# Kernel tuning notes

Hardware: AMD Instinct MI355X
Metric: run time of the kernel (lower is better)

The kernel has to match this reference:

```python
import jax
import jax.numpy as jnp
from jax import lax

D_MODEL = 1024
BATCH = 16
SEQ = 256
DEPTH = 2
DEC_BATCH = 2
DEC_SEQ = 2048
PAST_LEN = 256

GRID_W = 64
HEAD_DIM = 64
NA_HEADS = 6
NA_WIN_ROWS = 8
NA_WIN_COLS = 16
ML_HEADS = 4
ML_CHUNK = 64
GQA_HEADS = 6
GQA_KV_HEADS = 2
Q_BLOCK = 128
ROPE_THETA = 10000.0
N_EXPERTS = 16
EC_CAPACITY = 2
EXPERT_HIDDEN = 2816
NORM_EPS = 1e-6
NA_W = NA_HEADS * HEAD_DIM
ML_W = ML_HEADS * HEAD_DIM
GQA_W = GQA_HEADS * HEAD_DIM
GQA_KV_W = GQA_KV_HEADS * HEAD_DIM
MIX_W = NA_W + ML_W + GQA_W
N_GATES = 4 * ML_HEADS
PROJ_SIZES = (NA_W, NA_W, NA_W, ML_W, ML_W, ML_W, ML_W, N_GATES, GQA_W, GQA_KV_W, GQA_KV_W)
PROJ_W = 3 * NA_W + 4 * ML_W + N_GATES + GQA_W + 2 * GQA_KV_W
DEEPNORM_ALPHA = (2 * DEPTH) ** 0.25
DEEPNORM_BETA = (8 * DEPTH) ** -0.25
ATTN_SCALE = HEAD_DIM ** -0.5
F32 = jnp.float32


def layer_norm(x, g, b):
    xf = x.astype(F32)
    mu = jnp.mean(xf, -1, keepdims=True)
    var = jnp.mean(jnp.square(xf - mu), -1, keepdims=True)
    return ((xf - mu) * lax.rsqrt(var + NORM_EPS) * g + b).astype(x.dtype)


def rms_norm(x, g):
    xf = x.astype(F32)
    return (xf * lax.rsqrt(jnp.mean(xf * xf, -1, keepdims=True) + NORM_EPS) * g).astype(x.dtype)


def adaln_modulation(cond, ada_w, ada_b):
    m = jax.nn.silu(cond) @ ada_w + ada_b
    return jnp.split(m, 6, axis=-1)


def modulate(x, shift, scale):
    return x * (1.0 + scale[:, None, :]) + shift[:, None, :]


def heads(a):
    return a.reshape(*a.shape[:-1], a.shape[-1] // HEAD_DIM, HEAD_DIM)


def split_projection(z):
    parts, start = [], 0
    for size in PROJ_SIZES:
        parts.append(z[..., start:start + size])
        start += size
    return parts


def axial_rope(n_tokens):
    t = jnp.arange(n_tokens)
    row = (t // GRID_W).astype(F32)
    col = (t % GRID_W).astype(F32)
    half = HEAD_DIM // 2
    inv = ROPE_THETA ** (-jnp.arange(0, half, 2, dtype=F32) / half)
    ang_r = row[:, None] * inv
    ang_c = col[:, None] * inv
    ang = jnp.concatenate([ang_r, ang_r, ang_c, ang_c], -1)
    return jnp.cos(ang), jnp.sin(ang)


def rotate_half(x):
    x1, x2 = jnp.split(x, 2, -1)
    return jnp.concatenate([-x2, x1], -1)


def apply_axial_rope(x, cos, sin):
    xf = x.astype(F32)
    xr, xc = jnp.split(xf, 2, -1)
    rot = jnp.concatenate([rotate_half(xr), rotate_half(xc)], -1)
    return (xf * cos[:, None, :] + rot * sin[:, None, :]).astype(x.dtype)


def dense_attention(q, k, v):
    B, S, Hq, d = q.shape
    Hk = k.shape[2]
    qg = q.reshape(B, S, Hk, Hq // Hk, d)
    s = jnp.einsum('bqhgd,bkhd->bhgqk', qg, k).astype(F32) * ATTN_SCALE
    p = jax.nn.softmax(s, -1).astype(v.dtype)
    o = jnp.einsum('bhgqk,bkhd->bqhgd', p, v)
    return o.reshape(B, S, Hq * d)


def neighbourhood_attention(q, k, v, rpb, ctx_k, ctx_v):
    B, L, H, d = q.shape
    rows = L // GRID_W
    kr = min(NA_WIN_ROWS, rows)
    kc = NA_WIN_COLS
    r = jnp.arange(rows)
    row_start = jnp.clip(r - kr // 2, 0, rows - kr)
    row_idx = row_start[:, None] + jnp.arange(kr)
    cq = jnp.arange(GRID_W)
    col_start = jnp.clip(cq - kc // 2, 0, GRID_W - kc)
    ck = jnp.arange(GRID_W)
    in_win = (ck[None, :] >= col_start[:, None]) & (ck[None, :] < col_start[:, None] + kc)
    dr = row_idx - r[:, None]
    dc = jnp.clip(ck[None, :] - cq[:, None], -(kc - 1), kc - 1)
    bias = rpb[:, dr[:, None, :, None] + NA_WIN_ROWS - 1, dc[None, :, None, :] + NA_WIN_COLS - 1]
    bias = jnp.transpose(bias, (1, 2, 0, 3, 4)).astype(F32)
    qg = q.reshape(B, rows, GRID_W, H, d)
    kg = k.reshape(B, rows, GRID_W, H, d)[:, row_idx]
    vg = v.reshape(B, rows, GRID_W, H, d)[:, row_idx]
    s_loc = jnp.einsum('brwhd,brjkhd->brwhjk', qg, kg).astype(F32) * ATTN_SCALE + bias[None]
    s_loc = jnp.where(in_win[None, None, :, None, None, :], s_loc, -jnp.inf)
    s_ctx = jnp.einsum('brwhd,bphd->brwhp', qg, ctx_k).astype(F32) * ATTN_SCALE
    n_loc = kr * GRID_W
    s = jnp.concatenate([s_loc.reshape(B, rows, GRID_W, H, n_loc), s_ctx], -1)
    p = jax.nn.softmax(s, -1).astype(v.dtype)
    p_loc = p[..., :n_loc].reshape(B, rows, GRID_W, H, kr, GRID_W)
    p_ctx = p[..., n_loc:]
    o = jnp.einsum('brwhjk,brjkhd->brwhd', p_loc, vg) + jnp.einsum('brwhp,bphd->brwhd', p_ctx, ctx_v)
    return o.reshape(B, L, H * d)


def gqa_latent(q, k, v, ctx_k, ctx_v):
    B, L, Hq, d = q.shape
    Hk = k.shape[2]
    keys = jnp.concatenate([ctx_k, k], 1)
    vals = jnp.concatenate([ctx_v, v], 1)
    qb = q.reshape(B, L // Q_BLOCK, Q_BLOCK, Hk, Hq // Hk, d).transpose(1, 0, 2, 3, 4, 5)

    def block(qi):
        s = jnp.einsum('bqhgd,bkhd->bhgqk', qi, keys).astype(F32) * ATTN_SCALE
        p = jax.nn.softmax(s, -1).astype(vals.dtype)
        return jnp.einsum('bhgqk,bkhd->bqhgd', p, vals)

    o = lax.map(block, qb)
    return o.transpose(1, 0, 2, 3, 4, 5).reshape(B, L, Hq * d)


def mlstm_chunked(q, k, v, log_i, log_f, c0, n0, m0):
    B, H, L, d = q.shape
    T = ML_CHUNK
    nc = L // T

    def to_chunks(a):
        return jnp.moveaxis(a.reshape(B, H, nc, T, *a.shape[3:]), 2, 0)

    xs = tuple(to_chunks(a) for a in (q, k, v, log_i, log_f))
    causal = jnp.tril(jnp.ones((T, T), bool))

    def step(carry, inp):
        c, n, m = carry
        qc, kc, vc, ic, fc = inp
        b = jnp.cumsum(fc, -1)
        dmat = b[..., :, None] - b[..., None, :] + ic[..., None, :]
        dmat = jnp.where(causal, dmat, -jnp.inf)
        m_inter = b + m[..., None]
        m_j = jnp.maximum(m_inter, jnp.max(dmat, -1))
        w = jnp.exp(dmat - m_j[..., None])
        decay = jnp.exp(m_inter - m_j)
        qk = jnp.einsum('bhjd,bhsd->bhjs', qc, kc) * w
        num = decay[..., None] * jnp.einsum('bhjk,bhkv->bhjv', qc, c) + jnp.einsum('bhjs,bhsv->bhjv', qk, vc)
        den = decay * jnp.einsum('bhjk,bhk->bhj', qc, n) + jnp.sum(qk, -1)
        h = num / jnp.maximum(jnp.abs(den), jnp.exp(-m_j))[..., None]
        b_last = b[..., -1]
        g = b_last[..., None] - b + ic
        m_new = jnp.maximum(b_last + m, jnp.max(g, -1))
        ws = jnp.exp(g - m_new[..., None])
        d_last = jnp.exp(b_last + m - m_new)
        c_new = d_last[..., None, None] * c + jnp.einsum('bhs,bhsk,bhsv->bhkv', ws, kc, vc)
        n_new = d_last[..., None] * n + jnp.einsum('bhs,bhsk->bhk', ws, kc)
        return (c_new, n_new, m_new), h

    (c, n, m), h = lax.scan(step, (c0, n0, m0), xs)
    h = jnp.moveaxis(h, 0, 2).reshape(B, H, L, d)
    return h, c, n, m


def mlstm_mix(ml, norm_g, c0, n0, m0):
    q, k, v, o, g = ml
    gi_f, gf_f, gi_b, gf_b = [jnp.swapaxes(a, 1, 2) for a in jnp.split(g.astype(F32), 4, -1)]
    c0, n0, m0 = c0.astype(F32), n0.astype(F32), m0.astype(F32)
    h_f, cf, nf, mf = mlstm_chunked(q, k, v, gi_f, jax.nn.log_sigmoid(gf_f), c0[:, 0], n0[:, 0], m0[:, 0])
    flip = lambda a: jnp.flip(a, 2)
    h_b, cb, nb, mb = mlstm_chunked(flip(q), flip(k), flip(v), flip(gi_b), jax.nn.log_sigmoid(flip(gf_b)),
                                    c0[:, 1], n0[:, 1], m0[:, 1])
    h = h_f + flip(h_b)
    mu = jnp.mean(h, -1, keepdims=True)
    var = jnp.mean(jnp.square(h - mu), -1, keepdims=True)
    h = (h - mu) * lax.rsqrt(var + NORM_EPS)
    B, H, L, d = h.shape
    h = jnp.swapaxes(h, 1, 2).reshape(B, L, H * d) * norm_g
    out = (h * jax.nn.sigmoid(o.astype(F32))).astype(o.dtype)
    return out, (jnp.stack([cf, cb], 1), jnp.stack([nf, nb], 1), jnp.stack([mf, mb], 1))


def mixer_inputs(h, w_in, b_gate, qk_norm_g):
    z = h @ w_in
    na_q, na_k, na_v, ml_q, ml_k, ml_v, ml_o, ml_g, gq_q, gq_k, gq_v = split_projection(z)
    to_bhld = lambda a: jnp.swapaxes(heads(a), 1, 2).astype(F32)
    na = (heads(na_q), heads(na_k), heads(na_v))
    ml = (to_bhld(ml_q), to_bhld(ml_k) * ATTN_SCALE, to_bhld(ml_v), ml_o, ml_g + b_gate)
    gq = (rms_norm(heads(gq_q), qk_norm_g[0]), rms_norm(heads(gq_k), qk_norm_g[1]), heads(gq_v))
    return na, ml, gq


def context_mixers(h, w_in, b_gate, qk_norm_g, ml_norm_g):
    na, ml, gq = mixer_inputs(h, w_in, b_gate, qk_norm_g)
    B = h.shape[0]
    zc = jnp.zeros((B, 2, ML_HEADS, HEAD_DIM, HEAD_DIM), F32)
    zn = jnp.zeros((B, 2, ML_HEADS, HEAD_DIM), F32)
    zm = jnp.zeros((B, 2, ML_HEADS), F32)
    out_a = dense_attention(*na)
    out_b, (sc, sn, sm) = mlstm_mix(ml, ml_norm_g, zc, zn, zm)
    out_c = dense_attention(*gq)
    mixed = jnp.concatenate([out_a, out_b, out_c], -1)
    return mixed, (na[1], na[2], gq[1], gq[2], sc, sn, sm)


def latent_mixers(h, w_in, b_gate, qk_norm_g, ml_norm_g, rpb, ck_a, cv_a, ck_c, cv_c, sc, sn, sm):
    na, ml, gq = mixer_inputs(h, w_in, b_gate, qk_norm_g)
    out_a = neighbourhood_attention(na[0], na[1], na[2], rpb, ck_a, cv_a)
    out_b, _ = mlstm_mix(ml, ml_norm_g, sc, sn, sm)
    cos, sin = axial_rope(h.shape[1])
    out_c = gqa_latent(apply_axial_rope(gq[0], cos, sin), apply_axial_rope(gq[1], cos, sin), gq[2], ck_c, cv_c)
    return jnp.concatenate([out_a, out_b, out_c], -1)


def expert_choice_ffn(x, router_w, w_gate, w_up, w_down):
    n = x.shape[0]
    cap = EC_CAPACITY * n // N_EXPERTS
    aff = jax.nn.softmax((x @ router_w).astype(F32), -1)
    g, idx = lax.top_k(aff.T, cap)
    xe = x[idx]
    hid = jax.nn.silu(jnp.einsum('ecd,edf->ecf', xe, w_gate)) * jnp.einsum('ecd,edf->ecf', xe, w_up)
# ... rest of the reference not shown
```

## Files before the change

### kernel.hip

```cpp
#ifndef EMU
#include <hip/hip_runtime.h>
#define DEV __device__ __forceinline__
#else
#define DEV static inline __attribute__((always_inline))
#endif
#include <stdint.h>
#include <stddef.h>

#ifndef CFG_D
#define CFG_D 1024
#define CFG_BATCH 16
#define CFG_SEQ 256
#define CFG_DEC_BATCH 2
#define CFG_DEC_SEQ 2048
#define CFG_PAST 256
#define CFG_EH 2816
#endif
constexpr int D = CFG_D, BATCH = CFG_BATCH, SEQ = CFG_SEQ, DEC_BATCH = CFG_DEC_BATCH, DEC_SEQ = CFG_DEC_SEQ, PAST = CFG_PAST, EH = CFG_EH;
constexpr int DEPTH = 2, HD = 64, NAH = 6, MLH = 4, GQH = 6, GQKV = 2, NEXP = 16, GRIDW = 64;
constexpr int NP = BATCH * SEQ, NS = DEC_BATCH * DEC_SEQ, NT = NP + NS, NCOND = 1 + DEC_BATCH;
constexpr int PROJ_W = 2832, MIXW = 1024;
constexpr int CAP_P = SEQ / 8, CAP_S = DEC_SEQ / 8, SLOTS = BATCH * CAP_P + DEC_BATCH * CAP_S;
constexpr int ROWS = DEC_SEQ / GRIDW, KR = ROWS < 8 ? ROWS : 8, KC = 16;
constexpr int NCH_P = SEQ / 64, NCH_S = DEC_SEQ / 64;
// ... 157 lines not shown
DEV int get_tid() { int t = threadIdx.x; asm volatile("" : "+v"(t)); return t; }
#endif
struct UnitIter { int i, end, step; };
DEV UnitIter unit_iter(int NU) {
    const int G = (int)gridDim.x, b = (int)blockIdx.x;
    UnitIter it;
#ifndef XCD_MODE
#define XCD_MODE 0
#endif
    if ((G & 7) == 0 && (NU & 7) == 0) { const int W = G >> 3, x = XCD_MODE ? b / W : b & 7, j = XCD_MODE ? b % W : b >> 3, C = NU >> 3; it.i = x * C + j; it.end = (x + 1) * C; it.step = W; }
    else { it.i = b; it.end = NU; it.step = G; }
    return it;
}
DEV int tok_cond(int t) { return t < NP ? 0 : 1 + (t - NP) / DEC_SEQ; }

#ifndef EMU
#define XB_TMO      128
#define XB_XCNT(j)  (256  + 64 * (j))
#define XB_XSUB(j)  (1280 + 64 * (j))
#define XB_XGEN(j)  (2304 + 64 * (j))
#define XB_TOP      3328
#define XB_TOPGEN   3392
#define XCD_BAR_WORDS 3456
#define XB_SPIN_CAP (1u << 20)
#define LAS __attribute__((address_space(3)))
__device__ __forceinline__ unsigned xb_ld(unsigned* p)              { return __hip_atomic_load(p, __ATOMIC_RELAXED, __HIP_MEMORY_SCOPE_AGENT); }
__device__ __forceinline__ unsigned xb_add(unsigned* p, unsigned v) { return __hip_atomic_fetch_add(p, v, __ATOMIC_RELAXED, __HIP_MEMORY_SCOPE_AGENT); }
__device__ __forceinline__ unsigned xb_xcc_id() { return (unsigned)__builtin_amdgcn_s_getreg((3 << 11) | 20) & 0xFu; }
#define XB_SPIN(cond, bar) do { unsigned _sp = 0; while (cond) { __builtin_amdgcn_s_sleep(1); \
    if ((++_sp & 255u) == 0u) { if (xb_ld(&(bar)[XB_TMO])) break; if (_sp > XB_SPIN_CAP) { atomicAdd(&(bar)[XB_TMO], 1u); break; } } } } while (0)
struct XcdBarrier { unsigned* bar; unsigned x; volatile LAS unsigned* st; };
__device__ __forceinline__ XcdBarrier xcd_barrier_post(unsigned* bar, volatile LAS unsigned* st) {
    XcdBarrier b; b.bar = bar; b.x = xb_xcc_id(); b.st = st;
    if (threadIdx.x == 0) (void)xb_add(&bar[XB_XCNT(b.x)], 1u);
    return b;
}
__device__ __forceinline__ void xcd_barrier_complete(unsigned* bar, unsigned x, unsigned& nloc, unsigned& nx) {
    const unsigned G = gridDim.x * gridDim.y * gridDim.z;
    unsigned sum, cnt, mine, sp = 0u;
    for (;;) {
        sum = 0u; cnt = 0u; mine = 0u;
#pragma unroll
        for (unsigned j = 0; j < 16; ++j) { const unsigned c = xb_ld(&bar[XB_XCNT(j)]); sum += c; cnt += (c > 0u) ? 1u : 0u; mine = (j == x) ? c : mine; }
        if (sum == G) break;
        __builtin_amdgcn_s_sleep(1);
        if ((++sp & 255u) == 0u) { if (xb_ld(&bar[XB_TMO])) break; if (sp > XB_SPIN_CAP) { atomicAdd(&bar[XB_TMO], 1u); break; } }
    }
    nloc = mine > 0u ? mine : 1u; nx = cnt > 0u ? cnt : 1u;
}
__device__ __forceinline__ void xcd_barrier(const XcdBarrier& b) {
    asm volatile("s_waitcnt vmcnt(0)" ::: "memory");
    __syncthreads();
    if (threadIdx.x == 0) {
        unsigned* bar = b.bar;
        __builtin_amdgcn_s_waitcnt(0);
        unsigned nloc = b.st[0], nx = b.st[1];
        if (nloc == 0u) { xcd_barrier_complete(bar, b.x, nloc, nx); b.st[0] = nloc; b.st[1] = nx; }
        const unsigned old = xb_add(&bar[XB_XSUB(b.x)], 1u);
        const unsigned gen = old / nloc;
        if (old + 1u == (gen + 1u) * nloc) {
            __builtin_amdgcn_fence(__ATOMIC_RELEASE, "agent");
            asm volatile("s_waitcnt vmcnt(0)" ::: "memory");
            const unsigned og = xb_add(&bar[XB_TOP], 1u);
            const unsigned tg = og / nx;
            if (og + 1u == (tg + 1u) * nx) xb_add(&bar[XB_TOPGEN], 1u);
            else XB_SPIN(xb_ld(&bar[XB_TOPGEN]) == tg, bar);
            __builtin_amdgcn_fence(__ATOMIC_ACQUIRE, "agent");
            xb_add(&bar[XB_XGEN(b.x)], 1u);
            asm volatile("s_waitcnt vmcnt(0)" ::: "memory");
        } else {
            XB_SPIN(xb_ld(&bar[XB_XGEN(b.x)]) == gen, bar);
            __builtin_amdgcn_fence(__ATOMIC_ACQUIRE, "agent");
            asm volatile("s_waitcnt vmcnt(0)" ::: "memory");
        }
    }
    __syncthreads();
}
#endif
constexpr int QUEUE_WORD0 = 4096;

constexpr int LROW = 144;
constexpr int GEMM_AS = 256 * LROW;
constexpr int GEMM_BS = 64 * (256 * 2 + 64);
constexpr int SMEM_BYTES = 2 * GEMM_AS + 2 * GEMM_BS + 64;
constexpr int SMEM_XB = 2 * GEMM_AS + 2 * GEMM_BS;

#ifdef EMU
struct BufRsrc { const char* base; };
DEV BufRsrc make_rsrc(const void* p) { BufRsrc r; r.base = (const char*)p; return r; }
DEV float buf_load_f32(BufRsrc r, unsigned voff, unsigned soff) { return *(const float*)(r.base + voff + soff); }
DEV u4v buf_load_b128(BufRsrc r, unsigned voff, unsigned soff) { return *(const u4v*)(r.base + voff + soff); }
#else
typedef __amdgpu_buffer_rsrc_t BufRsrc;
DEV BufRsrc make_rsrc(const void* p) { return __builtin_amdgcn_make_buffer_rsrc((void*)p, 0, 0x7fffffff, 0x00020000); }
DEV float buf_load_f32(BufRsrc r, unsigned voff, unsigned soff) { return __builtin_bit_cast(float, __builtin_amdgcn_raw_buffer_load_b32(r, voff, soff, 0)); }
DEV u4v buf_load_b128(BufRsrc r, unsigned voff, unsigned soff) { return __builtin_amdgcn_raw_buffer_load_b128(r, voff, soff, 0); }
#endif
#ifdef EMU
#define WAVE_SYNC() do { (void)__shfl(0, 0); } while (0)
#else
#define WAVE_SYNC() asm volatile("s_waitcnt lgkmcnt(0)" ::: "memory")
#endif
DEV char* wave_stage_ptr(char* smem, int wave) { return smem + (wave < 4 ? GEMM_AS + wave * 9216 : 2 * GEMM_AS + GEMM_BS + (wave - 4) * 9216); }
DEV void stage64_write_bf16(char* stg, int tt, const f16v& v0, const f16v& v1, int l31, int h) {
    char* row = stg + (tt * 32 + l31) * LROW;
#pragma unroll
    for (int ft = 0; ft < 2; ++ft) {
        const f16v& v = ft ? v1 : v0;
#pragma unroll
        for (int g = 0; g < 4; ++g) { u2v pk; pk[0] = pack2(v[4 * g], v[4 * g + 1]); pk[1] = pack2(v[4 * g + 2], v[4 * g + 3]); *(u2v*)(row + (ft * 32 + 8 * g + 4 * h) * 2) = pk; }
    }
}
DEV void stage64_write4(char* stg, int row, int col, float a, float b, float c, float d) {
    u2v pk; pk[0] = pack2(a, b); pk[1] = pack2(c, d); *(u2v*)(stg + row * LROW + col * 2) = pk;
}
DEV void stage64_flush_bf16(const char* stg, bf16_t* dst0, size_t row_stride, int lane) {
    WAVE_SYNC();
#pragma unroll
    for (int i = 0; i < 8; ++i) { const int r = (lane >> 3) + 8 * i, c = lane & 7; const u4v v = *(const u4v*)(stg + r * LROW + c * 16); *(u4v*)(dst0 + (size_t)r * row_stride + c * 8) = v; }
    WAVE_SYNC();
}
template <int NTW, int VAR, class Epi>
DEV void gemm_tile(char* smem, BufRsrc ars, unsigned ao0, unsigned ao1, unsigned ao2, unsigned ao3,
                   BufRsrc brs, unsigned bvo, unsigned blds, unsigned ldb4, int K, Epi&& epi) {
    constexpr int BN = 64 * NTW, NLD = 2 * NTW, KSTEP = 64 / NLD, RSB = BN * 2 + 64;
    const int tid = get_tid(), lane = tid & 63, wave = tid >> 6, wm = wave & 3, wn = wave >> 2, h = lane >> 5, l31 = lane & 31;
    char* As = smem; char* Bs = smem + 2 * GEMM_AS;
    constexpr int BSZ = GEMM_BS;
    const int ar = tid >> 3, ac = tid & 7;
    u4v areg[2]; f4v b0[NLD], b1[NLD];
    if (VAR & 3) { for (int i = 0; i < 2; ++i) areg[i] = (u4v){1u, 2u, 3u, 4u}; for (int j = 0; j < NLD; ++j) { b0[j] = (f4v){1.f, 1.f, 1.f, 1.f}; b1[j] = (f4v){2.f, 2.f, 2.f, 2.f}; } }
    f16v acc[NTW][2];
#pragma unroll
    for (int i = 0; i < NTW; ++i) { acc[i][0] = f16zero(); acc[i][1] = f16zero(); }
    auto gloadA = [&](int k0, bool real, int half) {
        if (VAR & 2) return;
        const unsigned so = real ? k0 * 2 : 0u;
        areg[0] = buf_load_b128(ars, real ? (half ? ao2 : ao0) : 0u, so); areg[1] = buf_load_b128(ars, real ? (half ? ao3 : ao1) : 0u, so);
    };
    auto gloadB = [&](int k0, bool real, f4v (&br)[NLD]) {
        if (VAR & 1) return;
        const unsigned vo = real ? bvo : 0u; const int kk = real ? k0 : 0;
        unsigned so = (unsigned)kk * ldb4;
#pragma unroll
        for (int j = 0; j < NLD; ++j) { br[j] = __builtin_bit_cast(f4v, buf_load_b128(brs, vo, so)); so += KSTEP * ldb4; SGPR_PIN(so); }
    };
    auto lstoreA = [&](int buf, int half) {
        if (VAR & 16) return;
        char* ab = As + buf * GEMM_AS + (ar + half * 128) * LROW + ac * 16;
        *(u4v*)(ab) = areg[0]; *(u4v*)(ab + 64 * LROW) = areg[1];
    };
    auto lstoreB = [&](int buf, const f4v (&br)[NLD]) {
        if (VAR & 16) return;
        char* bb = Bs + buf * BSZ + blds;
#pragma unroll
        for (int j = 0; j < NLD; ++j) { u2v v; v[0] = pack2(br[j][0], br[j][1]); v[1] = pack2(br[j][2], br[j][3]); *(u2v*)(bb + j * KSTEP * RSB) = v; }
    };
    const unsigned btr = (unsigned)(8 * h + ((lane & 15) >> 2)) * RSB + (unsigned)((((lane >> 4) & 1) * 16 + 4 * (lane & 3)) * 2) + (unsigned)(wn * NTW * 32) * 2;
    const unsigned atr = (unsigned)(wm * 64 + l31) * LROW + h * 16;
    auto rdw = [&](int buf, int s, int ft) -> s8v {
        const char* bb = Bs + buf * BSZ + btr + s * 16 * RSB + ft * 64;
        const s4v lo = lds_tr16(bb), hi = lds_tr16(bb + 4 * RSB);
        s8v wf; wf[0] = lo[0]; wf[1] = lo[1]; wf[2] = lo[2]; wf[3] = lo[3]; wf[4] = hi[0]; wf[5] = hi[1]; wf[6] = hi[2]; wf[7] = hi[3];
        return wf;
    };
    auto compute2 = [&](int buf, int s0) {
        if (VAR & 8) return;
        const char* ab = As + buf * GEMM_AS + atr;
        s8v xa[2];
        xa[0] = *(const s8v*)(ab + s0 * 32); xa[1] = *(const s8v*)(ab + 32 * LROW + s0 * 32);
        s8v wcur = rdw(buf, s0, 0);
#pragma unroll
        for (int g = 0; g < 2 * NTW; ++g) {
            const int ft = g % NTW;
            s8v wnext = wcur;
            if (g + 1 < 2 * NTW) wnext = rdw(buf, s0 + (g + 1) / NTW, (g + 1) % NTW);
            if (VAR & 4) { acc[ft][0][0] += __builtin_bit_cast(float, (int)wcur[0] | ((int)xa[0][1] << 16)); acc[ft][1][0] += __builtin_bit_cast(float, (int)wcur[1] | ((int)xa[1][1] << 16)); }
            else { acc[ft][0] = mfma32(wcur, xa[0], acc[ft][0]); acc[ft][1] = mfma32(wcur, xa[1], acc[ft][1]); }
            if (g == NTW - 1) { xa[0] = *(const s8v*)(ab + (s0 + 1) * 32); xa[1] = *(const s8v*)(ab + 32 * LROW + (s0 + 1) * 32); }
            wcur = wnext;
            SCHED_FENCE();
        }
    };
    const int nk = K / 64;
    if (NTW == 2) {
        u4v a0[4], a1[4];
        if (VAR & 3) { for (int i = 0; i < 4; ++i) { a0[i] = (u4v){1u, 2u, 3u, 4u}; a1[i] = (u4v){1u, 2u, 3u, 4u}; } }
        auto gA = [&](int k0, bool real, u4v (&ar4)[4]) {
            if (VAR & 2) return;
            const unsigned so = real ? k0 * 2 : 0u;
            ar4[0] = buf_load_b128(ars, real ? ao0 : 0u, so); ar4[1] = buf_load_b128(ars, real ? ao1 : 0u, so);
            ar4[2] = buf_load_b128(ars, real ? ao2 : 0u, so); ar4[3] = buf_load_b128(ars, real ? ao3 : 0u, so);
        };
        auto sA = [&](int buf, const u4v (&ar4)[4]) {
            if (VAR & 16) return;
            char* ab = As + buf * GEMM_AS + ar * LROW + ac * 16;
#pragma unroll
            for (int i = 0; i < 4; ++i) *(u4v*)(ab + i * 64 * LROW) = ar4[i];
        };
        gA(0, true, a0); gloadB(0, true, b0); gA(64, true, a1); gloadB(64, true, b1);
        sA(0, a0); lstoreB(0, b0);
        __syncthreads();
        for (int kt = 0; kt < nk; kt += 2) {
            const bool t2 = kt + 2 < nk;
            gA((kt + 2) * 64, t2, a0); gloadB((kt + 2) * 64, t2, b0);
            compute2(0, 0); compute2(0, 2);
            sA(1, a1); lstoreB(1, b1);
            __syncthreads();
            gA((kt + 3) * 64, t2, a1); gloadB((kt + 3) * 64, t2, b1);
            compute2(1, 0); compute2(1, 2);
            sA(0, a0); lstoreB(0, b0);
            __syncthreads();
        }
    } else {
    gloadA(0, true, 0); gloadB(0, true, b0); lstoreA(0, 0); gloadA(0, true, 1); gloadB(64, true, b1); lstoreA(0, 1); lstoreB(0, b0);
    __syncthreads();
    for (int kt = 0; kt < nk; kt += 2) {
        const bool t2 = kt + 2 < nk;
        gloadA((kt + 1) * 64, true, 0);
        compute2(0, 0);
        lstoreA(1, 0);
        gloadA((kt + 1) * 64, true, 1);
        gloadB((kt + 2) * 64, t2, b0);
        compute2(0, 2);
        lstoreA(1, 1); lstoreB(1, b1);
        __syncthreads();
        gloadA((kt + 2) * 64, t2, 0);
        compute2(1, 0);
        lstoreA(0, 0);
        gloadA((kt + 2) * 64, t2, 1);
        gloadB((kt + 3) * 64, t2, b1);
        compute2(1, 2);
        lstoreA(0, 1); lstoreB(0, b0);
        __syncthreads();
    }
    }
    if (VAR & 32) { float t = 0.f; for (int i = 0; i < NTW; ++i) t += acc[i][0][0] + acc[i][1][5]; if (t == 123.456f) *(float*)smem = t; }
    else epi(acc);
}

DEV void phase_ada(const Params& p, char* smem) {
    const int tid = get_tid();
    float* siluS = (float*)smem;
    float* red = (float*)(smem + NCOND * D * 4);
    for (int i = tid; i < NCOND * D; i += 512) {
        const int cnd = i / D, k = i % D;
        const float c = cnd == 0 ? p.in[I_CCTX][k] : p.in[I_C][(cnd - 1) * D + k];
        siluS[i] = c / (1.f + expf(-c));
    }
    __syncthreads();
    constexpr int CPL = 6 * D / 32, NCHUNK = DEPTH * CPL, KG = D / 16;
    float* mods = (float*)(p.ws + WS_MODS);
    const int col = tid & 31, kg = tid >> 5;
    for (int u = blockIdx.x; u < NCHUNK; u += gridDim.x) {
        const int l = u / CPL, c0 = (u % CPL) * 32;
        const float* W = p.in[I_ADAW] + (size_t)l * D * 6 * D + c0 + col;
        float acc[NCOND];
#pragma unroll
        for (int c = 0; c < NCOND; ++c) acc[c] = 0.f;
#pragma unroll 8
        for (int k = kg * KG; k < kg * KG + KG; ++k) {
            const float w = W[(size_t)k * 6 * D];
// ... 510 lines not shown
                u2v pk; pk[0] = pack2(o[dt][4 * g] * inv, o[dt][4 * g + 1] * inv); pk[1] = pack2(o[dt][4 * g + 2] * inv, o[dt][4 * g + 3] * inv);
                *(u2v*)(po + dt * 32 + 8 * g + 4 * h) = pk;
            }
    }
}

DEV int ml_sidx(int grp, int b, int head, int c) { return grp == 0 ? ((b * MLH + head) * NCH_P + c) : BATCH * MLH * NCH_P + ((b * MLH + head) * NCH_S + c); }
DEV float lane_prefix_sum(float v, int lane) { for (int dlt = 1; dlt < 64; dlt <<= 1) { const float o = __shfl(v, lane - dlt); if (lane >= dlt) v += o; } return v; }
DEV float lane_prefix_max(float v, int lane) { for (int dlt = 1; dlt < 64; dlt <<= 1) { const float o = __shfl(v, lane - dlt); if (lane >= dlt) v = fmaxf(v, o); } return v; }

DEV void mlstm_summary_unit(const Params& p, char* smem, int grp, int b, int head, int c) {
    const int tid = get_tid(), lane = tid & 63, wave = tid >> 6, h = lane >> 5, l31 = lane & 31;
    char* KT = smem;
    char* VT = smem + 2 * ATT_TILE;
    float* wsS = (float*)(smem + 3 * ATT_TILE);
    float* scal = wsS + 128;
    const int tb = (grp == 0 ? b * SEQ : NP + b * DEC_SEQ) + c * 64;
    const float* gates = (const float*)(p.ws + WS_GATES);
    if (wave == 0) {
        const float* gr = gates + (size_t)(tb + lane) * 16;
        const float i_f = gr[head], lf_f = logsigmoidf_(gr[4 + head]), i_b = gr[8 + head], lf_b = logsigmoidf_(gr[12 + head]);
        const float pf = lane_prefix_sum(lf_f, lane), pb = lane_prefix_sum(lf_b, lane);
        const float tot_f = __shfl(pf, 63), tot_b = __shfl(pb, 63);
        const float g_f = (tot_f - pf) + i_f, g_b = (pb - lf_b) + i_b;
        const float G_f = wave_max(g_f), G_b = wave_max(g_b);
        wsS[lane] = expf(g_f - G_f); wsS[64 + lane] = expf(g_b - G_b);
        if (lane == 0) { scal[0] = tot_f; scal[1] = tot_b; scal[2] = G_f; scal[3] = G_b; }
    }
    __syncthreads();
    {
        const int tau = tid >> 3, ch = tid & 7;
        const u4v kv = *(const u4v*)((const bf16_t*)(p.ws + WS_MLK) + (size_t)(tb + tau) * 256 + head * 64 + ch * 8);
        const u4v vv = *(const u4v*)((const bf16_t*)(p.ws + WS_MLV) + (size_t)(tb + tau) * 256 + head * 64 + ch * 8);
        const float wf = wsS[tau], wb = wsS[64 + tau];
#pragma unroll
        for (int j = 0; j < 8; ++j) {
            const bf16_t kb = (bf16_t)(kv[j >> 1] >> (16 * (j & 1))), vb = (bf16_t)(vv[j >> 1] >> (16 * (j & 1)));
            const int dim = ch * 8 + j; const float kf = bf2f(kb);
            *(bf16_t*)(KT + dim * LROW + tau * 2) = f2bf(kf * wf);
            *(bf16_t*)(KT + ATT_TILE + dim * LROW + tau * 2) = f2bf(kf * wb);
            *(bf16_t*)(VT + dim * LROW + tau * 2) = vb;
        }
    }
    __syncthreads();
    float* sum = (float*)(p.ws + WS_MLSUM);
    const int sidx = ml_sidx(grp, b, head, c);
    {
        const int dir = wave >> 2, mi = (wave >> 1) & 1, ni = wave & 1;
        f16v acc = f16zero();
#pragma unroll
        for (int s = 0; s < 4; ++s) {
            const s8v af = *(const s8v*)(KT + dir * ATT_TILE + (mi * 32 + l31) * LROW + (16 * s + 8 * h) * 2);
            const s8v bf = *(const s8v*)(VT + (ni * 32 + l31) * LROW + (16 * s + 8 * h) * 2);
            acc = mfma32(af, bf, acc);
        }
        float* U = sum + (size_t)(sidx * 2 + dir) * MLSUM_STRIDE;
#pragma unroll
        for (int r = 0; r < 16; ++r) U[(mi * 32 + (r & 3) + 8 * (r >> 2) + 4 * h) * 64 + ni * 32 + l31] = acc[r];
    }
    if (tid < 128) {
        const int dir = tid >> 6, kd = tid & 63;
        float s = 0.f;
        for (int tau = 0; tau < 64; ++tau) s += bf2f(*(const bf16_t*)(KT + dir * ATT_TILE + kd * LROW + tau * 2));
        float* E = sum + (size_t)(sidx * 2 + dir) * MLSUM_STRIDE;
        E[4096 + kd] = s;
        if (kd == 0) { E[4160] = scal[dir]; E[4161] = scal[2 + dir]; }
    }
    __syncthreads();
}

DEV void mlstm_output_unit(const Params& p, char* smem, int l, int grp, int b, int head, int c) {
    const int tid = get_tid(), lane = tid & 63, wave = tid >> 6, h = lane >> 5, l31 = lane & 31;
    const int nc = grp ? NCH_S : NCH_P;
    char* Qs = smem;
    char* Ks = smem + 2 * ATT_TILE;
    char* VT = smem + 4 * ATT_TILE;
    char* CT = smem + 6 * ATT_TILE;
    char* QK = smem + 8 * ATT_TILE;
    float* hS = (float*)(smem + 10 * ATT_TILE);
    float* vec = hS + 2 * 64 * 68;
    float* aS = vec; float* MjS = vec + 128; float* bS = vec + 256; float* nS = vec + 384; float* denp = vec + 512; float* qnS = vec + 768; float* scal = vec + 896;
    const int tb = (grp == 0 ? b * SEQ : NP + b * DEC_SEQ) + c * 64;
    const float* sum = (const float*)(p.ws + WS_MLSUM);
#pragma unroll
    for (int dir = 0; dir < 2; ++dir) {
        float C[8], nst = 0.f, m;
        if (grp == 0) {
#pragma unroll
            for (int i = 0; i < 8; ++i) C[i] = 0.f;
            m = 0.f;
        } else {
            const size_t sb = (((size_t)b * DEPTH + l) * 2 + dir) * MLH + head;
#pragma unroll
            for (int i = 0; i < 8; ++i) C[i] = p.in[I_SC][sb * 4096 + tid + 512 * i];
            if (tid < 64) nst = p.in[I_SN][sb * 64 + tid];
            m = p.in[I_SM][sb];
        }
        const int nsteps = dir == 0 ? c : nc - 1 - c;
        const bool fin = (grp == 0) && (dir == 0 ? c == nc - 1 : c == 0);
        {
            float A = 0.f, G = -1e30f;
            if (lane < nsteps) { const float* E = sum + (size_t)(ml_sidx(grp, b, head, dir == 0 ? lane : nc - 1 - lane) * 2 + dir) * MLSUM_STRIDE; A = E[4160]; G = E[4161]; }
            const float P = lane_prefix_sum(A, lane);
            const float T = __shfl(P, 63);
            const float ev = lane < nsteps ? G + (T - P) : -1e30f;
            const float mc = fmaxf(m + T, wave_max(ev));
            const float coef = lane < nsteps ? expf(ev - mc) : 0.f;
            const float coef0 = expf(m + T - mc);
#pragma unroll
            for (int i = 0; i < 8; ++i) C[i] *= coef0;
            nst *= coef0;
#pragma unroll 4
            for (int st = 0; st < nsteps; ++st) {
                const float* E = sum + (size_t)(ml_sidx(grp, b, head, dir == 0 ? st : nc - 1 - st) * 2 + dir) * MLSUM_STRIDE;
                const float cf = __shfl(coef, st);
#pragma unroll
                for (int i = 0; i < 8; ++i) C[i] += cf * E[tid + 512 * i];
                if (tid < 64) nst += cf * E[4096 + tid];
            }
            m = mc;
        }
#pragma unroll
        for (int i = 0; i < 8; ++i) { const int e = tid + 512 * i; *(bf16_t*)(CT + dir * ATT_TILE + (e & 63) * LROW + (e >> 6) * 2) = f2bf(C[i]); }
        if (tid < 64) nS[dir * 64 + tid] = nst;
        if (tid == 0) scal[dir] = m;
        if (fin) {
            const float* E = sum + (size_t)(ml_sidx(grp, b, head, c) * 2 + dir) * MLSUM_STRIDE;
            const float A = E[4160], G = E[4161];
            const float m_new = fmaxf(A + m, G);
            const float sc = expf(A + m - m_new), su = expf(G - m_new);
            const size_t ob = (((size_t)b * DEPTH + l) * 2 + dir) * MLH + head;
#pragma unroll
            for (int i = 0; i < 8; ++i) p.out[O_MC + ob * 4096 + tid + 512 * i] = sc * C[i] + su * E[tid + 512 * i];
            if (tid < 64) p.out[O_MN + ob * 64 + tid] = sc * nst + su * E[4096 + tid];
            if (tid == 0) p.out[O_MM + ob] = m_new;
        }
    }
    {
        const int row = tid >> 3, ch = tid & 7;
#pragma unroll
        for (int dir = 0; dir < 2; ++dir) {
            const int tok = tb + (dir ? 63 - row : row);
            const size_t off = (size_t)tok * 256 + head * 64 + ch * 8;
            *(u4v*)(Qs + dir * ATT_TILE + row * LROW + ch * 16) = *(const u4v*)((const bf16_t*)(p.ws + WS_MLQ) + off);
            *(u4v*)(Ks + dir * ATT_TILE + row * LROW + ch * 16) = *(const u4v*)((const bf16_t*)(p.ws + WS_MLK) + off);
            const u4v vv = *(const u4v*)((const bf16_t*)(p.ws + WS_MLV) + off);
#pragma unroll
            for (int j = 0; j < 8; ++j) *(bf16_t*)(VT + dir * ATT_TILE + (ch * 8 + j) * LROW + row * 2) = (bf16_t)(vv[j >> 1] >> (16 * (j & 1)));
        }
    }
    __syncthreads();
    if (wave < 2) {
        const int dir = wave;
        const float* gr = (const float*)(p.ws + WS_GATES) + (size_t)(tb + (dir ? 63 - lane : lane)) * 16;
        const float ig = gr[dir * 8 + head], lf = logsigmoidf_(gr[dir * 8 + 4 + head]);
        const float bj = lane_prefix_sum(lf, lane);
        const float a = ig - bj;
        const float Pj = lane_prefix_max(a, lane);
        aS[dir * 64 + lane] = a; bS[dir * 64 + lane] = bj; MjS[dir * 64 + lane] = fmaxf(scal[dir], Pj);
    } else if (wave < 4) {
        const int dir = wave - 2;
        float s = 0.f;
        for (int k = 0; k < 64; ++k) s += bf2f(*(const bf16_t*)(Qs + dir * ATT_TILE + lane * LROW + k * 2)) * nS[dir * 64 + k];
        qnS[dir * 64 + lane] = s;
    }
    __syncthreads();
    const int dir = wave >> 2, rt = (wave >> 1) & 1, jt = wave & 1;
    const int j = jt * 32 + l31;
    const float Mj = MjS[dir * 64 + j];
    {
        f16v acc = f16zero();
#pragma unroll
        for (int s4 = 0; s4 < 4; ++s4) {
            const s8v af = *(const s8v*)(Ks + dir * ATT_TILE + (rt * 32 + l31) * LROW + (16 * s4 + 8 * h) * 2);
            const s8v bf = *(const s8v*)(Qs + dir * ATT_TILE + j * LROW + (16 * s4 + 8 * h) * 2);
            acc = mfma32(af, bf, acc);
        }
        float dsum = 0.f;
#pragma unroll
        for (int g = 0; g < 4; ++g) {
            float o[4];
#pragma unroll
            for (int q = 0; q < 4; ++q) {
                const int s = rt * 32 + 8 * g + 4 * h + q;
                const float w = s <= j ? expf(aS[dir * 64 + s] - Mj) : 0.f;
                o[q] = acc[4 * g + q] * w; dsum += o[q];
            }
            u2v pk; pk[0] = pack2(o[0], o[1]); pk[1] = pack2(o[2], o[3]);
            *(u2v*)(QK + dir * ATT_TILE + j * LROW + (rt * 32 + 8 * g + 4 * h) * 2) = pk;
        }
        dsum += __shfl_xor(dsum, 32);
        if (h == 0) denp[(dir * 2 + rt) * 64 + j] = dsum;
    }
    __syncthreads();
    {
        const float mst = scal[dir];
        const float decay = expf(mst - Mj);
        f16v acc = f16zero();
#pragma unroll
        for (int s4 = 0; s4 < 4; ++s4) {
            const s8v af = *(const s8v*)(CT + dir * ATT_TILE + (rt * 32 + l31) * LROW + (16 * s4 + 8 * h) * 2);
            const s8v bf = *(const s8v*)(Qs + dir * ATT_TILE + j * LROW + (16 * s4 + 8 * h) * 2);
            acc = mfma32(af, bf, acc);
        }
        acc *= decay;
#pragma unroll
        for (int s4 = 0; s4 < 4; ++s4) {
            const s8v af = *(const s8v*)(VT + dir * ATT_TILE + (rt * 32 + l31) * LROW + (16 * s4 + 8 * h) * 2);
            const s8v bf = *(const s8v*)(QK + dir * ATT_TILE + j * LROW + (16 * s4 + 8 * h) * 2);
            acc = mfma32(af, bf, acc);
        }
        const float den = decay * qnS[dir * 64 + j] + denp[(dir * 2) * 64 + j] + denp[(dir * 2 + 1) * 64 + j];
        const float dn = fmaxf(fabsf(den), expf(-(bS[dir * 64 + j] + Mj)));
        const float inv = 1.f / dn;
#pragma unroll
        for (int g = 0; g < 4; ++g) { f4v o; o[0] = acc[4 * g] * inv; o[1] = acc[4 * g + 1] * inv; o[2] = acc[4 * g + 2] * inv; o[3] = acc[4 * g + 3] * inv;
            *(f4v*)(hS + (dir * 64 + j) * 68 + rt * 32 + 8 * g + 4 * h) = o; }
    }
    __syncthreads();
    {
        const int tau = tid >> 3, v8 = (tid & 7) * 8;
        float hv[8]; float s = 0.f;
#pragma unroll
        for (int q = 0; q < 8; ++q) { hv[q] = hS[tau * 68 + v8 + q] + hS[(64 + 63 - tau) * 68 + v8 + q]; s += hv[q]; }
        s += __shfl_xor(s, 1); s += __shfl_xor(s, 2); s += __shfl_xor(s, 4);
        const float mu = s * (1.f / 64.f);
        float qq = 0.f;
#pragma unroll
        for (int q = 0; q < 8; ++q) { const float dlt = hv[q] - mu; qq += dlt * dlt; }
        qq += __shfl_xor(qq, 1); qq += __shfl_xor(qq, 2); qq += __shfl_xor(qq, 4);
        const float rstd = 1.f / sqrtf(qq * (1.f / 64.f) + EPS);
        const int t = tb + tau;
        const u4v ov = *(const u4v*)((const bf16_t*)(p.ws + WS_MLO) + (size_t)t * 256 + head * 64 + v8);
        const float* ng = p.in[I_MLG] + (size_t)l * 256 + head * 64 + v8;
        float o[8];
#pragma unroll
        for (int q = 0; q < 8; ++q) { const float og = bf2f((bf16_t)(ov[q >> 1] >> (16 * (q & 1)))); o[q] = (hv[q] - mu) * rstd * ng[q] * sigmoidf_(og); }
        u4v pk; pk[0] = pack2(o[0], o[1]); pk[1] = pack2(o[2], o[3]); pk[2] = pack2(o[4], o[5]); pk[3] = pack2(o[6], o[7]);
        *(u4v*)((bf16_t*)(p.ws + WS_MIXED) + (size_t)t * MIXW + 384 + head * 64 + v8) = pk;
    }
    __syncthreads();
}

DEV int queue_next(const Params& p, char* smem, int qi) {
    int* slot = (int*)(smem + SMEM_XB + 32);
    __syncthreads();
    if (threadIdx.x == 0) {
#ifdef EMU
        unsigned* w = (unsigned*)(p.ws + WS_BAR) + QUEUE_WORD0 + 64 * qi; *slot = (int)(*w)++;
#else
        *slot = (int)__hip_atomic_fetch_add((unsigned*)(p.ws + WS_BAR) + QUEUE_WORD0 + 64 * qi, 1u, __ATOMIC_RELAXED, __HIP_MEMORY_SCOPE_AGENT);
#endif
    }
    __syncthreads();
    return *slot;
}
DEV void phase_attn(const Params& p, char* smem, int l, int qi) {
    constexpr int QB_S = DEC_SEQ / 256, QB_P = SEQ / 256;
    constexpr int U_SG = DEC_BATCH * GQH * QB_S * 2, U_SN = DEC_BATCH * NAH * QB_S, U_PN = BATCH * NAH * QB_P, U_PG = BATCH * GQH * QB_P;
    constexpr int U_MP = BATCH * MLH * NCH_P, U_MS = DEC_BATCH * MLH * NCH_S;
    constexpr int NU = U_SG + U_SN + U_PN + U_PG + U_MP + U_MS;
    const bf16_t* naq = (const bf16_t*)(p.ws + WS_NAQ); const bf16_t* nak = (const bf16_t*)(p.ws + WS_NAK); const bf16_t* nav = (const bf16_t*)(p.ws + WS_NAV);
    const bf16_t* gqq = (const bf16_t*)(p.ws + WS_GQQ); const bf16_t* gqk = (const bf16_t*)(p.ws + WS_GQK); const bf16_t* gqv = (const bf16_t*)(p.ws + WS_GQV);
    bf16_t* mixed = (bf16_t*)(p.ws + WS_MIXED);
    for (;;) {
        int u = queue_next(p, smem, qi);
        if (u >= NU) break;
        AttnDesc d; d.na = 0; d.r0 = 0; d.rlo = 0; d.rpb = nullptr; d.part = nullptr; d.out = nullptr; d.ostride = MIXW; d.n0 = 0; d.k0 = d.v0 = nullptr; d.stride0 = 0;
        if (u < U_SG) {
            const int half = u & 1, qb = (u >> 1) % QB_S, qh = (u / (2 * QB_S)) % GQH, b = u / (2 * QB_S * GQH);
            const int kvh = qh / (GQH / GQKV);
            constexpr int NCT = PAST / 64, TT = NCT + DEC_SEQ / 64, H0 = TT / 2;
            const size_t tq = (size_t)NP + (size_t)b * DEC_SEQ + qb * 256;
            d.q = gqq + tq * 384 + qh * 64; d.qstride = 384;
            const bf16_t* lk = gqk + ((size_t)NP + (size_t)b * DEC_SEQ) * 128 + kvh * 64; const bf16_t* lv = gqv + ((size_t)NP + (size_t)b * DEC_SEQ) * 128 + kvh * 64;
            if (half == 0) {
                d.n0 = NCT; d.ntiles = H0; d.stride0 = 128;
                const size_t co = (((size_t)b * DEPTH + l) * PAST) * 128 + kvh * 64;
                d.k0 = (const bf16_t*)(p.ws + WS_CGQK) + co; d.v0 = (const bf16_t*)(p.ws + WS_CGQV) + co;
                d.k1 = lk; d.v1 = lv; d.stride1 = 128;
            } else {
                d.n0 = 0; d.ntiles = TT - H0; d.stride1 = 128;
                d.k1 = lk + (size_t)(H0 - NCT) * 64 * 128; d.v1 = lv + (size_t)(H0 - NCT) * 64 * 128;
            }
            d.part = (float*)(p.ws + WS_PART) + (size_t)u * PART_STRIDE;
        } else if (u < U_SG + U_SN) {
            const int uu = u - U_SG; const int qb = uu % QB_S, hd = (uu / QB_S) % NAH, b = uu / (QB_S * NAH);
            const size_t t0 = (size_t)NP + (size_t)b * DEC_SEQ;
            d.q = naq + (t0 + qb * 256) * 384 + hd * 64; d.qstride = 384;
            d.na = 1; d.r0 = qb * 4; d.rlo = na_row_start(d.r0);
            const int rhi = na_row_start(d.r0 + 3) + KR;
            d.n0 = PAST / 64; d.ntiles = d.n0 + (rhi - d.rlo); d.stride0 = 384; d.stride1 = 384;
            const size_t co = (((size_t)b * DEPTH + l) * PAST) * 384 + hd * 64;
            d.k0 = (const bf16_t*)(p.ws + WS_CNAK) + co; d.v0 = (const bf16_t*)(p.ws + WS_CNAV) + co;
            d.k1 = nak + (t0 + (size_t)d.rlo * 64) * 384 + hd * 64; d.v1 = nav + (t0 + (size_t)d.rlo * 64) * 384 + hd * 64;
            d.rpb = p.in[I_RPB] + ((size_t)l * NAH + hd) * 15 * 31;
            d.out = mixed + (t0 + qb * 256) * MIXW + hd * 64;
        } else if (u < U_SG + U_SN + U_PN) {
            const int uu = u - U_SG - U_SN; const int qb = uu % QB_P, hd = (uu / QB_P) % NAH, b = uu / (QB_P * NAH);
            const size_t t0 = (size_t)b * SEQ;
            d.q = naq + (t0 + qb * 256) * 384 + hd * 64; d.qstride = 384;
            d.n0 = 0; d.ntiles = SEQ / 64; d.stride1 = 384; d.k1 = nak + t0 * 384 + hd * 64; d.v1 = nav + t0 * 384 + hd * 64;
            d.out = mixed + (t0 + qb * 256) * MIXW + hd * 64;
        } else if (u < U_SG + U_SN + U_PN + U_PG) {
            const int uu = u - U_SG - U_SN - U_PN; const int qb = uu % QB_P, qh = (uu / QB_P) % GQH, b = uu / (QB_P * GQH);
            const int kvh = qh / (GQH / GQKV);
            const size_t t0 = (size_t)b * SEQ;
            d.q = gqq + (t0 + qb * 256) * 384 + qh * 64; d.qstride = 384;
            d.n0 = 0; d.ntiles = SEQ / 64; d.stride1 = 128; d.k1 = gqk + t0 * 128 + kvh * 64; d.v1 = gqv + t0 * 128 + kvh * 64;
            d.out = mixed + (t0 + qb * 256) * MIXW + 640 + qh * 64;
        } else {
            int uu = u - (U_SG + U_SN + U_PN + U_PG); const int grp = uu >= U_MP ? 1 : 0; if (grp) uu -= U_MP;
            const int nch = grp ? NCH_S : NCH_P;
            mlstm_summary_unit(p, smem, grp, uu / (nch * MLH), (uu / nch) % MLH, uu % nch);
        }
        if (u < U_SG + U_SN + U_PN + U_PG) attn_unit(smem, d);
    }
}

DEV void phase_mlout(const Params& p, char* smem, int l) {
    constexpr int QB_S = DEC_SEQ / 256;
    constexpr int U_MS = DEC_BATCH * MLH * NCH_S, U_MP = BATCH * MLH * NCH_P, U_CB = DEC_BATCH * GQH * QB_S;
    const int tid = get_tid();
    for (int u = blockIdx.x; u < U_MS + U_MP + U_CB; u += gridDim.x) {
        if (u < U_MS + U_MP) { const int grp = u < U_MS ? 1 : 0; const int uu = grp ? u : u - U_MS; const int nch = grp ? NCH_S : NCH_P;
            mlstm_output_unit(p, smem, l, grp, uu / (nch * MLH), (uu / nch) % MLH, uu % nch); }
        else {
            const int uu = u - U_MS - U_MP; const int qb = uu % QB_S, qh = (uu / QB_S) % GQH, b = uu / (QB_S * GQH);
            const float* p0 = (const float*)(p.ws + WS_PART) + (size_t)(2 * uu) * PART_STRIDE; const float* p1 = p0 + PART_STRIDE;
            const int q = tid >> 1, d0 = (tid & 1) * 32;
            const float m0 = p0[256 * 64 + q], m1 = p1[256 * 64 + q], l0 = p0[256 * 64 + 256 + q], l1 = p1[256 * 64 + 256 + q];
            const float m = fmaxf(m0, m1), w0 = exp2f(m0 - m), w1 = exp2f(m1 - m);
            const float inv = 1.f / (l0 * w0 + l1 * w1);
            bf16_t* dst = (bf16_t*)(p.ws + WS_MIXED) + ((size_t)NP + (size_t)b * DEC_SEQ + qb * 256 + q) * MIXW + 640 + qh * 64 + d0;
#pragma unroll
            for (int i = 0; i < 8; ++i) {
                const f4v a = *(const f4v*)(p0 + (size_t)q * 64 + d0 + 4 * i), bb = *(const f4v*)(p1 + (size_t)q * 64 + d0 + 4 * i);
                u2v pk; pk[0] = pack2((a[0] * w0 + bb[0] * w1) * inv, (a[1] * w0 + bb[1] * w1) * inv); pk[1] = pack2((a[2] * w0 + bb[2] * w1) * inv, (a[3] * w0 + bb[3] * w1) * inv);
                *(u2v*)(dst + 4 * i) = pk;
            }
        }
    }
}

constexpr int N_PHASES = 2 + 9 * DEPTH;
#ifndef EMU
typedef const __attribute__((address_space(4))) Params* KParamsPtr;
DEV void load_params(Params& p) {
    KParamsPtr kp = (KParamsPtr)__builtin_amdgcn_kernarg_segment_ptr();
    asm volatile("" : "+s"(kp));
#pragma unroll
    for (int i = 0; i < N_IN; ++i) p.in[i] = kp->in[i];
    p.out = kp->out; p.ws = kp->ws; p.ph0 = kp->ph0; p.ph1 = kp->ph1;
}
#endif
#ifdef EMU
static char emu_smem[SMEM_BYTES + 64];
#endif
__global__ void __launch_bounds__(512, 2) mega_kernel(Params p_) {
    const int ph0 = p_.ph0, ph1 = p_.ph1;
#ifdef EMU
    char* smem = emu_smem;
#define GRID_SYNC() do {} while (0)
#else
    extern __shared__ __attribute__((aligned(16))) char smem[];
    if (threadIdx.x == 0) *(u4v*)(smem + SMEM_XB) = (u4v){0u, 0u, 0u, 0u};
    __syncthreads();
    (void)xcd_barrier_post((unsigned*)(p_.ws + WS_BAR), (volatile LAS unsigned*)(smem + SMEM_XB));
    const bool multi = (ph1 - ph0) > 1;
#define GRID_SYNC() do { if (multi) { KParamsPtr kpb = (KParamsPtr)__builtin_amdgcn_kernarg_segment_ptr(); asm volatile("" : "+s"(kpb)); \
        XcdBarrier xb; xb.bar = (unsigned*)(kpb->ws + WS_BAR); xb.x = xb_xcc_id(); xb.st = (volatile LAS unsigned*)(smem + SMEM_XB); xcd_barrier(xb); } } while (0)
#endif
    int ph = 0;
#ifndef KIND_MASK
#define KIND_MASK 0x3ff
#endif
#ifdef EMU
#define LOAD_PARAMS() const Params& p = p_
#else
#define LOAD_PARAMS() Params p; load_params(p)
#endif
#ifndef DOUBLE_MASK
#define DOUBLE_MASK 0
#endif
#define PH_KIND() (ph == 0 ? 0 : ph == 1 + 9 * DEPTH ? 1 : 1 + (ph - 1) % 9)
#define RUN_PHASE(body) do { if (((KIND_MASK >> PH_KIND()) & 1) && ph >= ph0 && ph < ph1) { \
    if (DOUBLE_MASK && ((DOUBLE_MASK >> PH_KIND()) & 1)) { { const int rep_ = 1; LOAD_PARAMS(); body; } GRID_SYNC(); } \
    { const int rep_ = 0; LOAD_PARAMS(); body; } if (ph + 1 < ph1) GRID_SYNC(); } ++ph; } while (0)
    RUN_PHASE(phase_ada(p, smem));
    for (int l = 0; l < DEPTH; ++l) {
        RUN_PHASE(phase_rows<0>(p, smem, l));
        RUN_PHASE(phase_inproj<0>(p, smem, l));
        RUN_PHASE(phase_attn(p, smem, l, l + DEPTH * rep_));
        RUN_PHASE(phase_mlout(p, smem, l));
        RUN_PHASE(phase_outproj<0>(p, smem, l));
        RUN_PHASE(phase_rows<1>(p, smem, l));
        RUN_PHASE(phase_topk(p, smem));
        RUN_PHASE(phase_gateup<0>(p, smem, l));
        RUN_PHASE(phase_down<0>(p, smem, l));
    }
    RUN_PHASE(phase_rows<0>(p, smem, DEPTH));
}

#if !defined(EMU) && defined(PROBE_KIND)
__global__ void __launch_bounds__(512, 2) probe_kernel(Params p) {
    extern __shared__ __attribute__((aligned(16))) char smem[];
    for (int r = 0; r < PROBE_REPS; ++r) {
#if PROBE_KIND == 8
        phase_gateup<PROBE_VAR>(p, smem, 1);
#elif PROBE_KIND == 9
        phase_down<PROBE_VAR>(p, smem, 1);
#elif PROBE_KIND == 2
        phase_inproj<PROBE_VAR>(p, smem, 1);
#elif PROBE_KIND == 5
        phase_outproj<PROBE_VAR>(p, smem, 1);
#elif PROBE_KIND == 0
        phase_ada(p, smem);
#elif PROBE_KIND == 1
        phase_rows<0>(p, smem, 1);
#elif PROBE_KIND == 6
        phase_rows<1>(p, smem, 1);
#elif PROBE_KIND == 7
        phase_topk(p, smem);
#elif PROBE_KIND == 3
// ... 41 lines not shown
```

Measured before the change: 1.486 ms.

## Spread attention combine across waves and prefetch mLSTM output-unit inputs into registers

The phase_mlout split-KV combine used to be one block-sized unit per (batch, head, q-block) inside the same loop as the mLSTM output units. It now runs first as wave-granular tasks spread over all blocks. The mLSTM output unit now loads its q/k/v/o tiles and gate values into registers at entry, before the state-loading loop, so global latency overlaps earlier work. The diff also adds a VAR&64 probe variant, a PROBE_ATT filter and a 2 KB increase in shared memory, which may affect occupancy.

```diff
diff --git a/kernel.hip b/kernel.hip
--- a/kernel.hip
+++ b/kernel.hip
@@ -263,8 +263,9 @@
 constexpr int LROW = 144;
 constexpr int GEMM_AS = 256 * LROW;
 constexpr int GEMM_BS = 64 * (256 * 2 + 64);
-constexpr int SMEM_BYTES = 2 * GEMM_AS + 2 * GEMM_BS + 64;
 constexpr int SMEM_XB = 2 * GEMM_AS + 2 * GEMM_BS;
+constexpr int SMEM_AUX = SMEM_XB + 64;
+constexpr int SMEM_BYTES = SMEM_AUX + 2048;
 
 #ifdef EMU
 struct BufRsrc { const char* base; };
@@ -340,6 +341,7 @@
     const unsigned btr = (unsigned)(8 * h + ((lane & 15) >> 2)) * RSB + (unsigned)((((lane >> 4) & 1) * 16 + 4 * (lane & 3)) * 2) + (unsigned)(wn * NTW * 32) * 2;
     const unsigned atr = (unsigned)(wm * 64 + l31) * LROW + h * 16;
     auto rdw = [&](int buf, int s, int ft) -> s8v {
+        if (VAR & 64) { s8v z; for (int q = 0; q < 8; ++q) z[q] = (short)(0x3f80 + ft); return z; }
         const char* bb = Bs + buf * BSZ + btr + s * 16 * RSB + ft * 64;
         const s4v lo = lds_tr16(bb), hi = lds_tr16(bb + 4 * RSB);
         s8v wf; wf[0] = lo[0]; wf[1] = lo[1]; wf[2] = lo[2]; wf[3] = lo[3]; wf[4] = hi[0]; wf[5] = hi[1]; wf[6] = hi[2]; wf[7] = hi[3];
@@ -349,7 +351,7 @@
         if (VAR & 8) return;
         const char* ab = As + buf * GEMM_AS + atr;
         s8v xa[2];
-        xa[0] = *(const s8v*)(ab + s0 * 32); xa[1] = *(const s8v*)(ab + 32 * LROW + s0 * 32);
+        if (VAR & 64) { for (int q = 0; q < 8; ++q) { xa[0][q] = 0x3f80; xa[1][q] = 0x3f80; } } else { xa[0] = *(const s8v*)(ab + s0 * 32); xa[1] = *(const s8v*)(ab + 32 * LROW + s0 * 32); }
         s8v wcur = rdw(buf, s0, 0);
 #pragma unroll
         for (int g = 0; g < 2 * NTW; ++g) {
@@ -358,7 +360,7 @@
             if (g + 1 < 2 * NTW) wnext = rdw(buf, s0 + (g + 1) / NTW, (g + 1) % NTW);
             if (VAR & 4) { acc[ft][0][0] += __builtin_bit_cast(float, (int)wcur[0] | ((int)xa[0][1] << 16)); acc[ft][1][0] += __builtin_bit_cast(float, (int)wcur[1] | ((int)xa[1][1] << 16)); }
             else { acc[ft][0] = mfma32(wcur, xa[0], acc[ft][0]); acc[ft][1] = mfma32(wcur, xa[1], acc[ft][1]); }
-            if (g == NTW - 1) { xa[0] = *(const s8v*)(ab + (s0 + 1) * 32); xa[1] = *(const s8v*)(ab + 32 * LROW + (s0 + 1) * 32); }
+            if (g == NTW - 1 && !(VAR & 64)) { xa[0] = *(const s8v*)(ab + (s0 + 1) * 32); xa[1] = *(const s8v*)(ab + 32 * LROW + (s0 + 1) * 32); }
             wcur = wnext;
             SCHED_FENCE();
         }
@@ -1035,6 +1037,13 @@
     float* aS = vec; float* MjS = vec + 128; float* bS = vec + 256; float* nS = vec + 384; float* denp = vec + 512; float* qnS = vec + 768; float* scal = vec + 896;
     const int tb = (grp == 0 ? b * SEQ : NP + b * DEC_SEQ) + c * 64;
     const float* sum = (const float*)(p.ws + WS_MLSUM);
+    const size_t qoff = (size_t)(tb + (tid >> 3)) * 256 + head * 64 + (tid & 7) * 8;
+    const u4v q_r = *(const u4v*)((const bf16_t*)(p.ws + WS_MLQ) + qoff);
+    const u4v k_r = *(const u4v*)((const bf16_t*)(p.ws + WS_MLK) + qoff);
+    const u4v v_r = *(const u4v*)((const bf16_t*)(p.ws + WS_MLV) + qoff);
+    const u4v o_r = *(const u4v*)((const bf16_t*)(p.ws + WS_MLO) + qoff);
+    float g_i = 0.f, g_f = 0.f;
+    if (wave < 2) { const float* gr = (const float*)(p.ws + WS_GATES) + (size_t)(tb + (wave ? 63 - lane : lane)) * 16; g_i = gr[wave * 8 + head]; g_f = gr[wave * 8 + 4 + head]; }
 #pragma unroll
     for (int dir = 0; dir < 2; ++dir) {
         float C[8], nst = 0.f, m;
@@ -1093,20 +1102,17 @@
         const int row = tid >> 3, ch = tid & 7;
 #pragma unroll
         for (int dir = 0; dir < 2; ++dir) {
-            const int tok = tb + (dir ? 63 - row : row);
-            const size_t off = (size_t)tok * 256 + head * 64 + ch * 8;
-            *(u4v*)(Qs + dir * ATT_TILE + row * LROW + ch * 16) = *(const u4v*)((const bf16_t*)(p.ws + WS_MLQ) + off);
-            *(u4v*)(Ks + dir * ATT_TILE + row * LROW + ch * 16) = *(const u4v*)((const bf16_t*)(p.ws + WS_MLK) + off);
-            const u4v vv = *(const u4v*)((const bf16_t*)(p.ws + WS_MLV) + off);
-#pragma unroll
-            for (int j = 0; j < 8; ++j) *(bf16_t*)(VT + dir * ATT_TILE + (ch * 8 + j) * LROW + row * 2) = (bf16_t)(vv[j >> 1] >> (16 * (j & 1)));
+            const int pr = dir ? 63 - row : row;
+            *(u4v*)(Qs + dir * ATT_TILE + pr * LROW + ch * 16) = q_r;
+            *(u4v*)(Ks + dir * ATT_TILE + pr * LROW + ch * 16) = k_r;
+#pragma unroll
+            for (int j = 0; j < 8; ++j) *(bf16_t*)(VT + dir * ATT_TILE + (ch * 8 + j) * LROW + pr * 2) = (bf16_t)(v_r[j >> 1] >> (16 * (j & 1)));
         }
     }
     __syncthreads();
     if (wave < 2) {
         const int dir = wave;
-        const float* gr = (const float*)(p.ws + WS_GATES) + (size_t)(tb + (dir ? 63 - lane : lane)) * 16;
-        const float ig = gr[dir * 8 + head], lf = logsigmoidf_(gr[dir * 8 + 4 + head]);
+        const float ig = g_i, lf = logsigmoidf_(g_f);
         const float bj = lane_prefix_sum(lf, lane);
         const float a = ig - bj;
         const float Pj = lane_prefix_max(a, lane);
@@ -1184,7 +1190,7 @@
         qq += __shfl_xor(qq, 1); qq += __shfl_xor(qq, 2); qq += __shfl_xor(qq, 4);
         const float rstd = 1.f / sqrtf(qq * (1.f / 64.f) + EPS);
         const int t = tb + tau;
-        const u4v ov = *(const u4v*)((const bf16_t*)(p.ws + WS_MLO) + (size_t)t * 256 + head * 64 + v8);
+        const u4v ov = o_r;
         const float* ng = p.in[I_MLG] + (size_t)l * 256 + head * 64 + v8;
         float o[8];
 #pragma unroll
@@ -1219,6 +1225,9 @@
     for (;;) {
         int u = queue_next(p, smem, qi);
         if (u >= NU) break;
+#ifdef PROBE_ATT
+        if (qi >= 8) { const int cls = u < U_SG ? 1 : u < U_SG + U_SN ? 2 : u < U_SG + U_SN + U_PN + U_PG ? 3 : 4; if (cls != PROBE_ATT) continue; }
+#endif
         AttnDesc d; d.na = 0; d.r0 = 0; d.rlo = 0; d.rpb = nullptr; d.part = nullptr; d.out = nullptr; d.ostride = MIXW; d.n0 = 0; d.k0 = d.v0 = nullptr; d.stride0 = 0;
         if (u < U_SG) {
             const int half = u & 1, qb = (u >> 1) % QB_S, qh = (u / (2 * QB_S)) % GQH, b = u / (2 * QB_S * GQH);
@@ -1274,25 +1283,30 @@
 DEV void phase_mlout(const Params& p, char* smem, int l) {
     constexpr int QB_S = DEC_SEQ / 256;
     constexpr int U_MS = DEC_BATCH * MLH * NCH_S, U_MP = BATCH * MLH * NCH_P, U_CB = DEC_BATCH * GQH * QB_S;
-    const int tid = get_tid();
-    for (int u = blockIdx.x; u < U_MS + U_MP + U_CB; u += gridDim.x) {
-        if (u < U_MS + U_MP) { const int grp = u < U_MS ? 1 : 0; const int uu = grp ? u : u - U_MS; const int nch = grp ? NCH_S : NCH_P;
-            mlstm_output_unit(p, smem, l, grp, uu / (nch * MLH), (uu / nch) % MLH, uu % nch); }
-        else {
-            const int uu = u - U_MS - U_MP; const int qb = uu % QB_S, qh = (uu / QB_S) % GQH, b = uu / (QB_S * GQH);
-            const float* p0 = (const float*)(p.ws + WS_PART) + (size_t)(2 * uu) * PART_STRIDE; const float* p1 = p0 + PART_STRIDE;
-            const int q = tid >> 1, d0 = (tid & 1) * 32;
-            const float m0 = p0[256 * 64 + q], m1 = p1[256 * 64 + q], l0 = p0[256 * 64 + 256 + q], l1 = p1[256 * 64 + 256 + q];
+    const int tid = get_tid(), lane = tid & 63, wave = tid >> 6;
+    for (int tk = blockIdx.x + gridDim.x * wave; tk < U_CB * 4; tk += gridDim.x * 8) {
+        const int uu = tk >> 2, sl = tk & 3;
+        const int qb = uu % QB_S, qh = (uu / QB_S) % GQH, b = uu / (QB_S * GQH);
+        const float* p0 = (const float*)(p.ws + WS_PART) + (size_t)(2 * uu) * PART_STRIDE; const float* p1 = p0 + PART_STRIDE;
+        const int q = sl * 64 + (lane >> 1) + 32 * 0, d0 = (lane & 1) * 32;
+#pragma unroll
+        for (int hq = 0; hq < 2; ++hq) {
+            const int qq = q + 32 * hq;
+            const float m0 = p0[256 * 64 + qq], m1 = p1[256 * 64 + qq], l0 = p0[256 * 64 + 256 + qq], l1 = p1[256 * 64 + 256 + qq];
             const float m = fmaxf(m0, m1), w0 = exp2f(m0 - m), w1 = exp2f(m1 - m);
             const float inv = 1.f / (l0 * w0 + l1 * w1);
-            bf16_t* dst = (bf16_t*)(p.ws + WS_MIXED) + ((size_t)NP + (size_t)b * DEC_SEQ + qb * 256 + q) * MIXW + 640 + qh * 64 + d0;
+            bf16_t* dst = (bf16_t*)(p.ws + WS_MIXED) + ((size_t)NP + (size_t)b * DEC_SEQ + qb * 256 + qq) * MIXW + 640 + qh * 64 + d0;
 #pragma unroll
             for (int i = 0; i < 8; ++i) {
-                const f4v a = *(const f4v*)(p0 + (size_t)q * 64 + d0 + 4 * i), bb = *(const f4v*)(p1 + (size_t)q * 64 + d0 + 4 * i);
+                const f4v a = *(const f4v*)(p0 + (size_t)qq * 64 + d0 + 4 * i), bb = *(const f4v*)(p1 + (size_t)qq * 64 + d0 + 4 * i);
                 u2v pk; pk[0] = pack2((a[0] * w0 + bb[0] * w1) * inv, (a[1] * w0 + bb[1] * w1) * inv); pk[1] = pack2((a[2] * w0 + bb[2] * w1) * inv, (a[3] * w0 + bb[3] * w1) * inv);
                 *(u2v*)(dst + 4 * i) = pk;
             }
         }
+    }
+    for (int u = blockIdx.x; u < U_MS + U_MP; u += gridDim.x) {
+        const int grp = u < U_MS ? 1 : 0; const int uu = grp ? u : u - U_MS; const int nch = grp ? NCH_S : NCH_P;
+        mlstm_output_unit(p, smem, l, grp, uu / (nch * MLH), (uu / nch) % MLH, uu % nch);
     }
 }
 
```

Result: no change. 1.464 ms (-1.5%).
